# Performance work log

Measured on AMD Instinct MI355X. Metric: run time of the kernel, lower is better.

The kernel has to match this reference:

```python
import jax, jax.numpy as jnp
from jax import lax

D_MODEL = 1024
BATCH = 32
SEQ = 256
DEPTH = 2
DEC_BATCH = 2
DEC_SEQ = 2048
PAST_LEN = 256

GRID_W = 64
HEAD_DIM = 64
N_MOD = 9
D_FF = 2816
FFN_RES = 0.5
H_A = 8
NA_ROWS = 8
NA_COLS = 16
NA_KEY_COLS = 2 * NA_COLS
C_B = 512
CONV_W = 3
C_POOL = 512
POOL_WINDOWS = (2, 4, 8, 16)
N_POOL = 4
HQ_D = 8
HKV_D = 2
GQA_GROUP = HQ_D // HKV_D
ROPE_BASE = 10000.0
Q_BLOCK = 128
N_EVEN = (DEPTH + 1) // 2
N_ODD = DEPTH // 2
EVEN_IN = 3 * H_A * HEAD_DIM + 3 * C_B
EVEN_MIX = H_A * HEAD_DIM + C_B
ODD_IN = C_POOL + (HQ_D + 2 * HKV_D) * HEAD_DIM
ODD_MIX = C_POOL + HQ_D * HEAD_DIM
RMS_EPS = 1e-6
NEG_INF = -1e30


def rms_norm(x, g):
    xf = x.astype(jnp.float32)
    y = xf * lax.rsqrt(jnp.mean(xf * xf, axis=-1, keepdims=True) + RMS_EPS)
    return (y * g.astype(jnp.float32)).astype(x.dtype)


def modulate_norm(x, g, shift, scale):
    return rms_norm(x, g) * (1.0 + scale[:, None, :]) + shift[:, None, :]


def split_heads(t, n_heads):
    b, l, _ = t.shape
    return t.reshape(b, l, n_heads, HEAD_DIM).transpose(0, 2, 1, 3)


def merge_heads(t):
    b, h, l, d = t.shape
    return t.transpose(0, 2, 1, 3).reshape(b, l, h * d)


def swiglu(h, w1, w2):
    g, u = jnp.split(h @ w1, 2, axis=-1)
    return (jax.nn.silu(g) * u) @ w2


def axial_rope_tables(n_tokens):
    t = jnp.arange(n_tokens)
    row = (t // GRID_W).astype(jnp.float32)
    col = (t % GRID_W).astype(jnp.float32)
    n_freq = HEAD_DIM // 4
    inv = ROPE_BASE ** (-jnp.arange(n_freq, dtype=jnp.float32) / n_freq)
    ang = jnp.concatenate([row[:, None] * inv, col[:, None] * inv], axis=-1)
    return jnp.cos(ang), jnp.sin(ang)


def apply_rope(x, cos, sin):
    xr = x.astype(jnp.float32).reshape(*x.shape[:-1], HEAD_DIM // 2, 2)
    x0, x1 = xr[..., 0], xr[..., 1]
    out = jnp.stack([x0 * cos - x1 * sin, x0 * sin + x1 * cos], axis=-1)
    return out.reshape(x.shape).astype(x.dtype)


def dense_attention(q, k, v):
    b, hkv, g, lq, d = q.shape
    nb = lq // Q_BLOCK
    qb = q.reshape(b, hkv, g, nb, Q_BLOCK, d).transpose(3, 0, 1, 2, 4, 5)
    scale = HEAD_DIM ** -0.5

    def one_block(qi):
        s = jnp.einsum('bhgqd,bhkd->bhgqk', qi, k).astype(jnp.float32) * scale
        p = jax.nn.softmax(s, axis=-1).astype(v.dtype)
        return jnp.einsum('bhgqk,bhkd->bhgqd', p, v)

    o = lax.map(one_block, qb)
    return o.transpose(1, 2, 3, 0, 4, 5).reshape(b, hkv, g, lq, d)


def neighbourhood_attention(q, k, v, ck, cv, rpb):
    b, h, l, d = q.shape
    rows = l // GRID_W
    kr = min(NA_ROWS, rows)
    ncb = GRID_W // NA_COLS
    r = jnp.arange(rows)
    rs = jnp.clip(r - kr // 2, 0, rows - kr)
    rows_idx = rs[:, None] + jnp.arange(kr)[None, :]
    cq = jnp.arange(GRID_W).reshape(ncb, NA_COLS)
    cs_q = jnp.clip(cq - NA_COLS // 2, 0, GRID_W - NA_COLS)
    kb0 = jnp.clip(jnp.arange(ncb) * NA_COLS - NA_COLS // 2, 0, GRID_W - NA_KEY_COLS)
    cols_idx = kb0[:, None] + jnp.arange(NA_KEY_COLS)[None, :]
    kg = k.reshape(b, h, rows, GRID_W, d)
    vg = v.reshape(b, h, rows, GRID_W, d)
    ridx = rows_idx[:, None, :, None]
    cidx = cols_idx[None, :, None, :]
    kb = kg[:, :, ridx, cidx].reshape(b, h, rows, ncb, kr * NA_KEY_COLS, d)
    vb = vg[:, :, ridx, cidx].reshape(b, h, rows, ncb, kr * NA_KEY_COLS, d)
    kcol = cols_idx[:, None, :]
    valid = (kcol >= cs_q[..., None]) & (kcol < cs_q[..., None] + NA_COLS)
    col_off = jnp.clip(kcol - cq[..., None] + NA_COLS - 1, 0, 2 * NA_COLS - 2)
    row_off = rows_idx - r[:, None] + NA_ROWS - 1
    bias = rpb.astype(jnp.float32)[:, row_off[:, None, None, :, None], col_off[None, :, :, None, :]]
    bias = jnp.where(valid[None, None, :, :, None, :], bias, NEG_INF)
    bias = bias.reshape(h, rows, ncb, NA_COLS, kr * NA_KEY_COLS)
    qg = q.reshape(b, h, rows, ncb, NA_COLS, d)
    scale = HEAD_DIM ** -0.5
    s_loc = jnp.einsum('bhrjqd,bhrjkd->bhrjqk', qg, kb).astype(jnp.float32) * scale + bias[None]
    s_ctx = jnp.einsum('bhrjqd,bhkd->bhrjqk', qg, ck).astype(jnp.float32) * scale
    p = jax.nn.softmax(jnp.concatenate([s_loc, s_ctx], axis=-1), axis=-1).astype(v.dtype)
    n_loc = kr * NA_KEY_COLS
    o = (jnp.einsum('bhrjqk,bhrjkd->bhrjqd', p[..., :n_loc], vb)
         + jnp.einsum('bhrjqk,bhkd->bhrjqd', p[..., n_loc:], cv))
    return o.reshape(b, h, l, d)


def short_conv(x, w, bias):
    l = x.shape[1]
    pad = CONV_W // 2
    xp = jnp.pad(x, ((0, 0), (pad, CONV_W - 1 - pad), (0, 0)))
    y = xp[:, 0:l] * w[0]
    for j in range(1, CONV_W):
        y = y + xp[:, j:j + l] * w[j]
    return y + bias


def window_mean(csum, l, win):
    t = jnp.arange(l)
    lo = jnp.maximum(t - win // 2, 0)
    hi = jnp.minimum(t + win - win // 2, l)
    return (csum[:, hi] - csum[:, lo]) / (hi - lo).astype(jnp.float32)[None, :, None]


def even_mixer(h, w_in, rpb, conv_w, conv_b, w_out, ctx_kv):
    u = h @ w_in
    qa, ka, va, bg, cg, xb = jnp.split(u, 6, axis=-1)
    qa, ka, va = split_heads(qa, H_A), split_heads(ka, H_A), split_heads(va, H_A)
    if ctx_kv is None:
        a = dense_attention(qa[:, :, None], ka, va)[:, :, 0]
        new_kv = (ka, va)
    else:
        a = neighbourhood_attention(qa, ka, va, ctx_kv[0], ctx_kv[1], rpb)
        new_kv = None
    y_b = bg * short_conv(cg * xb, conv_w, conv_b)
    out = jnp.concatenate([merge_heads(a), y_b], axis=-1) @ w_out
    return out, new_kv


def odd_mixer(h, w_in, pool_w, pool_scale, q_norm, k_norm, w_out, ctx_kv):
    b, l, _ = h.shape
    u = h @ w_in
    uc, qd, kd, vd = jnp.split(u, [C_POOL, C_POOL + HQ_D * HEAD_DIM, C_POOL + (HQ_D + HKV_D) * HEAD_DIM], axis=-1)
    ug = uc.reshape(b, l, N_POOL, C_POOL // N_POOL)
    csum = jnp.concatenate([jnp.zeros_like(ug[:, :1], dtype=jnp.float32),
                            jnp.cumsum(ug.astype(jnp.float32), axis=1)], axis=1)
    pooled = jnp.stack([window_mean(csum[:, :, gi], l, w) for gi, w in enumerate(POOL_WINDOWS)], axis=2)
    pooled = (pooled - ug.astype(jnp.float32)).astype(h.dtype)
    yc = jnp.einsum('blgc,gce->blge', pooled, pool_w).reshape(b, l, C_POOL) * pool_scale
    q = rms_norm(split_heads(qd, HQ_D), q_norm)
    k = rms_norm(split_heads(kd, HKV_D), k_norm)
    v = split_heads(vd, HKV_D)
    if ctx_kv is None:
        k_all, v_all = k, v
        new_kv = (k, v)
    else:
        cos, sin = axial_rope_tables(l)
        q = apply_rope(q, cos, sin)
        k_all = jnp.concatenate([apply_rope(k, cos, sin), ctx_kv[0]], axis=2)
        v_all = jnp.concatenate([v, ctx_kv[1]], axis=2)
        new_kv = None
    o = dense_attention(q.reshape(b, HKV_D, GQA_GROUP, l, HEAD_DIM), k_all, v_all).reshape(b, HQ_D, l, HEAD_DIM)
    out = jnp.concatenate([yc, merge_heads(o)], axis=-1) @ w_out
    return out, new_kv


def trunk(x, cond, cache, mod_w, mod_b, norm_w, ffn_w1, ffn_w2,
          ev_w_in, ev_rpb, ev_conv_w, ev_conv_b, ev_w_out,
          od_w_in, od_pool_w, od_pool_scale, od_q_norm, od_k_norm, od_w_out):
    a_ks, a_vs, d_ks, d_vs = [], [], [], []
    for l in range(DEPTH):
        m = (jax.nn.silu(cond) @ mod_w[l] + mod_b[l]).reshape(cond.shape[0], N_MOD, D_MODEL)
        g = norm_w[l]
        hf = modulate_norm(x, g[0], m[:, 0], m[:, 1])
        x = x + FFN_RES * m[:, 2, None] * rms_norm(swiglu(hf, ffn_w1[l, 0], ffn_w2[l, 0]), g[1])
        hm = modulate_norm(x, g[2], m[:, 3], m[:, 4])
        i = l // 2
        if l % 2 == 0:
            ctx = None if cache is None else (cache[0][:, i], cache[1][:, i])
            out, kv = even_mixer(hm, ev_w_in[i], ev_rpb[i], ev_conv_w[i], ev_conv_b[i], ev_w_out[i], ctx)
            if kv is not None:
                a_ks.append(kv[0])
                a_vs.append(kv[1])
        else:
            ctx = None if cache is None else (cache[2][:, i], cache[3][:, i])
            out, kv = odd_mixer(hm, od_w_in[i], od_pool_w[i], od_pool_scale[i], od_q_norm[i], od_k_norm[i],
                                od_w_out[i], ctx)
            if kv is not None:
                d_ks.append(kv[0])
                d_vs.append(kv[1])
        x = x + m[:, 5, None] * rms_norm(out, g[3])
        hf = modulate_norm(x, g[4], m[:, 6], m[:, 7])
        x = x + FFN_RES * m[:, 8, None] * rms_norm(swiglu(hf, ffn_w1[l, 1], ffn_w2[l, 1]), g[5])
    return x, (a_ks, a_vs, d_ks, d_vs)


def setup_inputs(seed: int = 0) -> dict:
    key = jax.random.key(seed)
    ks = jax.random.split(key, 32)
    D = D_MODEL

    def nrm(k, shape, s):
        return jax.random.normal(k, shape, jnp.float32) * s

    return {
        "x_prompt": nrm(ks[0], (BATCH, SEQ, D), 1.0),
        "x_sample": nrm(ks[1], (DEC_BATCH, DEC_SEQ, D), 1.0),
        "cache_a_k": nrm(ks[2], (DEC_BATCH, N_EVEN, H_A, PAST_LEN, HEAD_DIM), 1.0),
        "cache_a_v": nrm(ks[3], (DEC_BATCH, N_EVEN, H_A, PAST_LEN, HEAD_DIM), 1.0),
        "cache_d_k": nrm(ks[4], (DEC_BATCH, N_ODD, HKV_D, PAST_LEN, HEAD_DIM), 1.0),
        "cache_d_v": nrm(ks[5], (DEC_BATCH, N_ODD, HKV_D, PAST_LEN, HEAD_DIM), 1.0),
        "c": nrm(ks[6], (DEC_BATCH, D), 1.0),
        "c_ctx": nrm(ks[7], (D,), 1.0),
        "mod_w": nrm(ks[8], (DEPTH, D, N_MOD * D), 0.5 * D ** -0.5),
        "mod_b": nrm(ks[9], (DEPTH, N_MOD * D), 0.01),
        "norm_w": 1.0 + nrm(ks[10], (DEPTH, 6, D), 0.05),
        "ffn_w1": nrm(ks[11], (DEPTH, 2, D, 2 * D_FF), D ** -0.5),
        "ffn_w2": nrm(ks[12], (DEPTH, 2, D_FF, D), D_FF ** -0.5),
        "ev_w_in": nrm(ks[13], (N_EVEN, D, EVEN_IN), D ** -0.5),
        "ev_rpb": nrm(ks[14], (N_EVEN, H_A, 2 * NA_ROWS - 1, 2 * NA_COLS - 1), 0.1),
        "ev_conv_w": nrm(ks[15], (N_EVEN, CONV_W, C_B), CONV_W ** -0.5),
        "ev_conv_b": nrm(ks[16], (N_EVEN, C_B), 0.01),
        "ev_w_out": nrm(ks[17], (N_EVEN, EVEN_MIX, D), EVEN_MIX ** -0.5),
        "od_w_in": nrm(ks[18], (N_ODD, D, ODD_IN), D ** -0.5),
        "od_pool_w": nrm(ks[19], (N_ODD, N_POOL, C_POOL // N_POOL, C_POOL // N_POOL), (C_POOL // N_POOL) ** -0.5),
        "od_pool_scale": 1.0 + nrm(ks[20], (N_ODD, C_POOL), 0.05),
        "od_q_norm": 1.0 + nrm(ks[21], (N_ODD, HEAD_DIM), 0.05),
        "od_k_norm": 1.0 + nrm(ks[22], (N_ODD, HEAD_DIM), 0.05),
        "od_w_out": nrm(ks[23], (N_ODD, ODD_MIX, D), ODD_MIX ** -0.5),
    }


def reference(x_prompt, x_sample, cache_a_k, cache_a_v, cache_d_k, cache_d_v, c, c_ctx,
              mod_w, mod_b, norm_w, ffn_w1, ffn_w2,
              ev_w_in, ev_rpb, ev_conv_w, ev_conv_b, ev_w_out,
              od_w_in, od_pool_w, od_pool_scale, od_q_norm, od_k_norm, od_w_out):
# ... rest of the reference not shown
```

## Files before the change

kernel.hip:

```cpp
#include <hip/hip_runtime.h>
#include <hip/hip_cooperative_groups.h>
#include <cstdio>
namespace cg = cooperative_groups;

typedef unsigned short u16;
using bf16x8 = __attribute__((ext_vector_type(8))) short;
using s16x4  = __attribute__((ext_vector_type(4))) short;
using f32x16 = __attribute__((ext_vector_type(16))) float;
#define DI __device__ __forceinline__
#define MFMA(a, b, c) __builtin_amdgcn_mfma_f32_32x32x16_bf16((a), (b), (c), 0, 0, 0)

constexpr int MTOK = 12288;
constexpr int MPR  = 8192;
constexpr int DM   = 1024;
constexpr int DFF  = 2816;
constexpr int NTHR = 512;
constexpr int LDS_BYTES = 131072;
constexpr int SROW = 72;

constexpr size_t OFF_SAK = 12582912, OFF_SAV = 16777216, OFF_SDK = 20971520, OFF_SDV = 22020096;

struct P {
  const float *x_prompt, *x_sample, *cache_a_k, *cache_a_v, *cache_d_k, *cache_d_v, *c, *c_ctx;
  const float *mod_w, *mod_b, *norm_w, *ffn_w1, *ffn_w2, *ev_w_in, *ev_rpb, *ev_conv_w, *ev_conv_b, *ev_w_out;
  const float *od_w_in, *od_pool_w, *od_pool_scale, *od_q_norm, *od_k_norm, *od_w_out;
  float* out;
  u16 *W1T, *W2T, *EVIN, *EVOUT, *ODIN, *ODOUT, *POOLW, *CAK, *CAVT, *CDK, *CDVT, *H, *ACTU, *VT, *KF;
  float *MOD, *X, *T;
  unsigned* BAR;
};
struct PA {
  const float* in[24];
  float* out;
  char* ws;
};
constexpr size_t al256(size_t b) { return (b + 255) & ~(size_t)255; }
constexpr size_t WO_W1T = 0;
constexpr size_t WO_W2T = WO_W1T + al256((size_t)4 * 5632 * 1024 * 2);
constexpr size_t WO_EVIN = WO_W2T + al256((size_t)4 * 1024 * 2816 * 2);
constexpr size_t WO_EVOUT = WO_EVIN + al256((size_t)3072 * 1024 * 2);
constexpr size_t WO_ODIN = WO_EVOUT + al256((size_t)1024 * 1024 * 2);
constexpr size_t WO_ODOUT = WO_ODIN + al256((size_t)1280 * 1024 * 2);
constexpr size_t WO_POOLW = WO_ODOUT + al256((size_t)1024 * 1024 * 2);
constexpr size_t WO_CAK = WO_POOLW + al256((size_t)512 * 512 * 2);
constexpr size_t WO_CAVT = WO_CAK + al256((size_t)262144 * 2);
constexpr size_t WO_CDK = WO_CAVT + al256((size_t)262144 * 2);
constexpr size_t WO_CDVT = WO_CDK + al256((size_t)65536 * 2);
constexpr size_t WO_H = WO_CDVT + al256((size_t)65536 * 2);
constexpr size_t WO_ACTU = WO_H + al256((size_t)12288 * 1024 * 2);
constexpr size_t WO_VT = WO_ACTU + al256((size_t)12288 * 3072 * 2);
constexpr size_t WO_MOD = WO_VT + al256((size_t)512 * 12288 * 2);
constexpr size_t WO_X = WO_MOD + al256((size_t)2 * 3 * 9216 * 4);
constexpr size_t WO_T = WO_X + al256((size_t)12288 * 1024 * 4);
constexpr size_t WO_BAR = WO_T + al256((size_t)12288 * 1024 * 4);
constexpr size_t WO_KF = WO_BAR + al256((size_t)3456 * 4);
constexpr size_t WO_END = WO_KF + al256((size_t)512 * 12288 * 2);

DI u16 f2bf(float x) { unsigned u = __float_as_uint(x); u += 0x7fffu + ((u >> 16) & 1u); return (u16)(u >> 16); }
DI float bf2f(u16 v) { return __uint_as_float(((unsigned)v) << 16); }
DI unsigned pack2(float a, float b) { unsigned r; asm("v_cvt_pk_bf16_f32 %0, %1, %2" : "=v"(r) : "v"(a), "v"(b)); return r; }
DI float wave_sum(float v) {
#pragma unroll
  for (int o = 32; o > 0; o >>= 1) v += __shfl_xor(v, o);
  return v;
}
DI float bflo(unsigned u) { return __uint_as_float(u << 16); }
DI float bfhi(unsigned u) { return __uint_as_float(u & 0xffff0000u); }

__device__ void mod_item(const P& p, int it, char* smem, int tidx) {
  float* sS = (float*)smem;
  float* red = sS + 3072;
  const int tid = tidx;
  const int l = it / 144, n0 = (it % 144) * 64;
  for (int i = tid; i < 3072; i += 256) {
    int r = i >> 10, k = i & 1023;
    float v = r == 0 ? p.c_ctx[k] : p.c[(r - 1) * 1024 + k];
    sS[i] = v / (1.f + expf(-v));
  }
  __syncthreads();
  const int kq = tid >> 4, cq = tid & 15;
  const float* w = p.mod_w + (size_t)l * 1024 * 9216 + (size_t)(kq * 64) * 9216 + n0 + cq * 4;
  float a00 = 0, a01 = 0, a02 = 0, a03 = 0, a10 = 0, a11 = 0, a12 = 0, a13 = 0, a20 = 0, a21 = 0, a22 = 0, a23 = 0;
#pragma unroll 1
  for (int k0 = 0; k0 < 64; k0 += 8) {
    float4 wv[8];
#pragma unroll
    for (int k = 0; k < 8; ++k) wv[k] = *(const float4*)(w + (size_t)(k0 + k) * 9216);
#pragma unroll
    for (int k = 0; k < 8; ++k) {
// ... 49 lines not shown
      const float* sp = cur.src + (size_t)(cur.k0 + r) * cur.N + cur.n0 + c4;
#pragma unroll
      for (int q = 0; q < 8; ++q) v[q] = *(const float4*)(sp + (size_t)(8 * q) * cur.N);
    }
    for (; tp < N_TR / 2; tp += G) {
      float* tpp = tl + r * 129 + c4;
#pragma unroll
      for (int q = 0; q < 8; ++q) { tpp[q * 8 * 129] = v[q].x; tpp[q * 8 * 129 + 1] = v[q].y; tpp[q * 8 * 129 + 2] = v[q].z; tpp[q * 8 * 129 + 3] = v[q].w; }
      __syncthreads();
      const TrItem me = cur;
      if (tp + G < N_TR / 2) {
        cur = tr_decode(p, 2 * (tp + G) + half);
        const float* sp = cur.src + (size_t)(cur.k0 + r) * cur.N + cur.n0 + c4;
#pragma unroll
        for (int q = 0; q < 8; ++q) v[q] = *(const float4*)(sp + (size_t)(8 * q) * cur.N);
      }
#pragma unroll
      for (int q = 0; q < 4; ++q) {
        int nn = (tid >> 3) + 32 * q, kc = tid & 7;
        int n = me.n0 + nn, nd = n;
        if (me.perm) nd = n < DFF ? ((n >> 5) * 64 + (n & 31)) : ((((n - DFF) >> 5) * 64) + 32 + ((n - DFF) & 31));
        const float* t = tl + (kc * 8) * 129 + nn;
        uint4 o;
        o.x = pack2(t[0], t[129]); o.y = pack2(t[258], t[387]); o.z = pack2(t[516], t[645]); o.w = pack2(t[774], t[903]);
        *(uint4*)(me.dst + (size_t)nd * me.Kd + me.k0 + kc * 8) = o;
      }
      __syncthreads();
    }
  }
  for (int pi = bid; pi < N_CC / 2; pi += G) {
    const int idx = 2 * pi + half;
    {
      int e0 = idx * 2048 + tid * 8;
#pragma unroll
      for (int j = 0; j < 8; ++j) {
        int e = e0 + j;
        if (e < 589824 && (e < 262144 || e >= 524288)) {
          const bool isA = e < 262144; const int q = isA ? e : e - 524288;
          const int x = q & 7, ln = (q >> 3) & 63, sub = (q >> 9) & 3, T = (q >> 11) & 7, bh = q >> 14;
          const int key = T * 32 + (ln & 31), d = sub * 16 + (ln >> 5) * 8 + x;
          const float v = (isA ? p.cache_a_k : p.cache_d_k)[(bh * 256 + key) * 64 + d];
          (isA ? p.CAK : p.CDK)[q] = f2bf(v);
        } else if (e < 655360) {
          const bool isA = e < 524288; const int q = isA ? e - 262144 : e - 589824;
          const int x = q & 7, ln = (q >> 3) & 63, sub = (q >> 9) & 3, T = (q >> 11) & 7, bh = q >> 14;
          const int dim = (sub >> 1) * 32 + (ln & 31), key = T * 32 + 16 * (sub & 1) + 8 * (x >> 2) + 4 * (ln >> 5) + (x & 3);
          const float v = (isA ? p.cache_a_v : p.cache_d_v)[(bh * 256 + key) * 64 + dim];
          (isA ? p.CAVT : p.CDVT)[q] = f2bf(v);
        }
        else { int q = e - 655360; int n = q >> 9, k = q & 511; if ((n >> 7) != (k >> 7)) p.POOLW[q] = 0; }
      }
    }
  }
}

template <int RMODE>
__device__ void r_phase(const P& p, bool first_unused, bool hasT_unused, const float* gT, const float* modg, int gate_idx, float gscale,
                        bool writeH, const float* g2, const float* modn, int shift_idx, int scale_idx, float* xdst, int gw, int W, int tidx) {
  const int lane = tidx & 63;
  constexpr bool first = RMODE == 0, hasT = RMODE != 0;
  constexpr int NR = 6;
  for (int t0 = gw; t0 < MTOK; t0 += NR * W) {
    float4 xf[NR][4];
    uint2 xq[NR][4], tq[NR][4];
#pragma unroll
    for (int r = 0; r < NR; ++r) {
      const int t = t0 + r * W;
// ... 45 lines not shown
        if (RMODE == 2) {
#pragma unroll
          for (int j = 0; j < 4; ++j) *(float4*)(xdst + (size_t)t * DM + lane * 4 + 256 * j) = x[j];
        } else {
#pragma unroll
          for (int j = 0; j < 4; ++j) {
            uint2 o; o.x = pack2(x[j].x, x[j].y); o.y = pack2(x[j].z, x[j].w);
            *(uint2*)((u16*)xdst + (size_t)t * DM + lane * 4 + 256 * j) = o;
          }
          float ss = 0.f;
#pragma unroll
          for (int j = 0; j < 4; ++j) ss += x[j].x * x[j].x + x[j].y * x[j].y + x[j].z * x[j].z + x[j].w * x[j].w;
          ss = wave_sum(ss);
          const float r2 = rsqrtf(ss * (1.f / 1024.f) + 1e-6f);
          const float* sh = modn + ci * 9216 + shift_idx * 1024;
          const float* sc = modn + ci * 9216 + scale_idx * 1024;
#pragma unroll
          for (int j = 0; j < 4; ++j) {
            int c = lane * 4 + 256 * j;
            float4 g4 = *(const float4*)(g2 + c), s4 = *(const float4*)(sc + c), h4 = *(const float4*)(sh + c);
            float h0 = x[j].x * r2 * g4.x * (1.f + s4.x) + h4.x;
            float h1 = x[j].y * r2 * g4.y * (1.f + s4.y) + h4.y;
            float h2 = x[j].z * r2 * g4.z * (1.f + s4.z) + h4.z;
            float h3 = x[j].w * r2 * g4.w * (1.f + s4.w) + h4.w;
            uint2 o; o.x = pack2(h0, h1); o.y = pack2(h2, h3);
            *(uint2*)(p.H + (size_t)t * DM + c) = o;
          }
        }
      }
    }
  }
}

enum { EPI_SWIGLU = 0, EPI_F32 = 1, EPI_EVIN = 2, EPI_ODIN = 3, EPI_POOL = 4 };
using f32x4 = __attribute__((ext_vector_type(4))) float;

DI int lds_byte2(int r, int c) {
  int st = (r >> 4) * 2 + (c >> 5), ob = (r & 15) * 64 + (c & 31) * 2;
  return st * 1024 + (ob ^ (((ob >> 9) & 1) << 5));
}
DI void stage_rc2(int b, int& R, int& C) {
  int st = b >> 10, sb = b & 1023, swz = sb ^ (((sb >> 9) & 1) << 5);
  R = (st >> 1) * 16 + (swz >> 6);
  C = (st & 1) * 32 + ((swz & 63) >> 1);
}
#define WAIT_V0() asm volatile("s_waitcnt vmcnt(0)" ::: "memory")

#define LDS_RD4(a, b, c, d, addr, o0, o1, o2, o3) asm volatile( \
    "ds_read_b128 %0, %4 offset:%5\n\tds_read_b128 %1, %4 offset:%6\n\tds_read_b128 %2, %4 offset:%7\n\tds_read_b128 %3, %4 offset:%8\n\ts_waitcnt lgkmcnt(0)" \
    : "=&v"(a), "=&v"(b), "=&v"(c), "=&v"(d) : "v"(addr), "n"(o0), "n"(o1), "n"(o2), "n"(o3) : "memory")
template <int EPI, int MF, bool TAIL = false>
__device__ __forceinline__ void gemm_phase(const P& p, const u16* __restrict__ A, const u16* __restrict__ Bt, int K,
                                           int nMT, int nNT, void* outp, int ldc, char* smem, int vbid, int G, int tidx, int tlimit = 1 << 30, int tbase = 0) {
  constexpr int TILE_B = 32768, STAGE_B = 65536;
  const int wid = __builtin_amdgcn_readfirstlane(tidx >> 6), lane = tidx & 63, wr = wid >> 2, wc = wid & 3, fr = lane & 15, fq = lane >> 4;
  int sOff0;
  { int R, C; stage_rc2(wid * 1024 + lane * 16, R, C); sOff0 = R * K + C; }
  const unsigned sOffB = (unsigned)sOff0 * 2u;
  const int aOff0 = lds_byte2(wr * (16 * MF) + fr, fq * 8);
  const int bOff0 = lds_byte2(wc * 64 + fr, fq * 8);
  const int ntiles = TAIL ? tlimit : min(nMT * nNT, tlimit), nt = K >> 6;
#define GLDS_STAGE(AB, BB, buf, kt) do { _Pragma("unroll") for (int i = 0; i < 4; ++i) { \
      if (wid + 8 * i < 4 * MF) __builtin_amdgcn_global_load_lds((const unsigned*)((const char*)((AB) + (size_t)(i * 64) * K + (kt) * 64) + sOffB), (unsigned*)(smem + (buf) * STAGE_B + wid * 1024 + i * 8192), 16, 0, 0); \
      __builtin_amdgcn_global_load_lds((const unsigned*)((const char*)((BB) + (size_t)(i * 64) * K + (kt) * 64) + sOffB), (unsigned*)(smem + (buf) * STAGE_B + TILE_B + wid * 1024 + i * 8192), 16, 0, 0); } } while (0)
#define TILE_COORDS(T, BR, BC) do { const int ts_ = TAIL ? tbase + ((T) >> 1) : (T); \
      const int grp_ = ts_ / (8 * nNT), r2_ = ts_ - grp_ * 8 * nNT; \
      BR = (grp_ * 8 + (r2_ & 7)) * (TAIL ? 192 : 32 * MF) + (TAIL ? ((T) & 1) * 96 : 0); BC = (r2_ >> 3) * 256; } while (0)
  if (vbid < ntiles) {
    int br_, bc_; TILE_COORDS(vbid, br_, bc_);
    GLDS_STAGE(A + (size_t)br_ * K, Bt + (size_t)bc_ * K, 0, 0);
  }
  for (int tile = vbid; tile < ntiles; tile += G) {
    int brow, bcol; TILE_COORDS(tile, brow, bcol);
    const u16* Ab = A + (size_t)brow * K;
    const u16* Bb = Bt + (size_t)bcol * K;
    f32x4 acc[MF][4];
#pragma unroll
    for (int m = 0; m < MF; ++m)
#pragma unroll
      for (int n = 0; n < 4; ++n) { acc[m][n][0] = 0.f; acc[m][n][1] = 0.f; acc[m][n][2] = 0.f; acc[m][n][3] = 0.f; }
#define LDS_RD(dst, base, off) asm volatile("ds_read_b128 %0, %1 offset:%2" : "=v"(dst) : "v"(base), "n"(off))
    bf16x8 A0[MF], B0[4], A1[MF], B1[4];
    const unsigned lbase = (unsigned)(size_t)(smem);
    WAIT_V0(); __syncthreads();
    if (nt > 1) GLDS_STAGE(Ab, Bb, 1, 1);
    asm volatile("s_waitcnt lgkmcnt(0)" ::: "memory");
// ... 15 lines not shown
      __builtin_amdgcn_sched_barrier(0);
#pragma unroll
      for (int m = 0; m < MF; ++m) {
        if (m == 0) asm volatile("s_waitcnt lgkmcnt(%5)" : "+v"(A0[0]), "+v"(B0[0]), "+v"(B0[1]), "+v"(B0[2]), "+v"(B0[3]) : "n"(4 + MF + MF - 1));
        else asm volatile("s_waitcnt lgkmcnt(%1)" : "+v"(A0[m]) : "n"(4 + MF + MF - 1 - m));
#pragma unroll
        for (int n = 0; n < 4; ++n) acc[m][n] = __builtin_amdgcn_mfma_f32_16x16x32_bf16(A0[m], B0[n], acc[m][n], 0, 0, 0);
        __builtin_amdgcn_sched_barrier(0);
      }
      if (MF == 3) asm volatile("s_waitcnt lgkmcnt(0)" : "+v"(A1[0]), "+v"(A1[1]), "+v"(A1[MF - 1]), "+v"(B1[0]), "+v"(B1[1]), "+v"(B1[2]), "+v"(B1[3]));
      else if (MF == 6) asm volatile("s_waitcnt lgkmcnt(0)" : "+v"(A1[0]), "+v"(A1[1]), "+v"(A1[2]), "+v"(A1[3]), "+v"(A1[4]), "+v"(A1[MF - 1]), "+v"(B1[0]), "+v"(B1[1]), "+v"(B1[2]), "+v"(B1[3]));
      else asm volatile("s_waitcnt lgkmcnt(0)" : "+v"(A1[0]), "+v"(A1[1]), "+v"(A1[2]), "+v"(A1[3]), "+v"(A1[4]), "+v"(A1[5]), "+v"(A1[MF - 2]), "+v"(A1[MF - 1]), "+v"(B1[0]), "+v"(B1[1]), "+v"(B1[2]), "+v"(B1[3]));
      WAIT_V0(); __syncthreads();
      if (t + 2 < nt) { GLDS_STAGE(Ab, Bb, cur, t + 2); }
      else if (t + 1 == nt && tile + G < ntiles) {
        int br_, bc_; TILE_COORDS(tile + G, br_, bc_);
        GLDS_STAGE(A + (size_t)br_ * K, Bt + (size_t)bc_ * K, 0, 0);
      }
      if (t + 1 < nt) {
#pragma unroll
        for (int n = 0; n < 4; ++n) LDS_RD(B0[n], lbn, n * 2048);
#pragma unroll
        for (int m = 0; m < MF; ++m) LDS_RD(A0[m], lan, m * 2048);
      }
      __builtin_amdgcn_sched_barrier(0);
#pragma unroll
      for (int m = 0; m < MF; ++m) {
#pragma unroll
        for (int n = 0; n < 4; ++n) acc[m][n] = __builtin_amdgcn_mfma_f32_16x16x32_bf16(A1[m], B1[n], acc[m][n], 0, 0, 0);
      }
      __builtin_amdgcn_sched_barrier(0);
    }
#undef LDS_RD
    int le = lane; asm volatile("" : "+v"(le));
    const int fre = le & 15, fqe = le >> 4;
    float* Ew = (float*)(smem + STAGE_B + wid * 4352);
    const int r0 = brow + wr * (16 * MF), c0 = bcol + wc * 64;
    constexpr int vlo = (EPI == EPI_EVIN) ? 1024 : 1152, vhi = (EPI == EPI_EVIN) ? 1536 : 1280;
    const bool isV = (EPI == EPI_EVIN || EPI == EPI_ODIN) && c0 >= vlo && c0 < vhi;
    float* sbase = nullptr; int hd = 0, nh = 8;
    if (EPI == EPI_EVIN) {
      if (c0 >= 512 && c0 < 1024) { sbase = p.out + OFF_SAK; hd = (c0 - 512) >> 6; }
      else if (c0 >= 1024 && c0 < 1536) { sbase = p.out + OFF_SAV; hd = (c0 - 1024) >> 6; }
    } else if (EPI == EPI_ODIN) {
      nh = 2;
      if (c0 >= 1152 && c0 < 1280) { sbase = p.out + OFF_SDV; hd = (c0 - 1152) >> 6; }
    }
    const int c4 = (le & 15) * 4;
    float4 psc = make_float4(1.f, 1.f, 1.f, 1.f);
    if (EPI == EPI_POOL) psc = *(const float4*)(p.od_pool_scale + c0 + c4);
    constexpr int ESZ = 2;
    char* orow = (EPI == EPI_SWIGLU)
        ? (char*)outp + ((size_t)(r0 + (le >> 3)) * ldc + (c0 >> 1) + (le & 7) * 4) * 2
        : (char*)outp + ((size_t)(r0 + (le >> 4)) * ldc + c0 + c4) * ESZ;
    const size_t rstride = (size_t)ldc * ESZ;
#pragma unroll
    for (int m = 0; m < MF; ++m) {
      asm volatile("" : "+v"(orow));
      const int rm = r0 + m * 16;
      float* srow = (sbase && rm < MPR) ? sbase + ((size_t)((rm >> 8) * nh + hd) * 256 + (rm & 255) + (le >> 4)) * 64 + c4 : nullptr;
      if (EPI == EPI_EVIN || EPI == EPI_ODIN) {
        if (isV) {
          const int t0 = rm + fqe * 4, kk16 = t0 & 15;
          u16* vb = p.VT + ((size_t)(((c0 - vlo) >> 6) * 384 + (t0 >> 5)) * 4 + ((t0 >> 4) & 1)) * 512 + (((kk16 >> 2) & 1) * 32) * 8 + (kk16 >> 3) * 4;
#pragma unroll
          for (int n = 0; n < 4; ++n) {
            const int dim = n * 16 + fre;
            uint2 o; o.x = pack2(acc[m][n][0], acc[m][n][1]); o.y = pack2(acc[m][n][2], acc[m][n][3]);
            *(uint2*)(vb + (dim >> 5) * 1024 + (dim & 31) * 8) = o;
          }
// ... 320 lines not shown
#define XB_TMO      128
#define XB_XCNT(j)  (256  + 64 * (j))
#define XB_XSUB(j)  (1280 + 64 * (j))
#define XB_XGEN(j)  (2304 + 64 * (j))
#define XB_TOP      3328
#define XB_TOPGEN   3392
#define XCD_BAR_WORDS 3456
#define XB_SPIN_CAP (1u << 20)
#define LAS __attribute__((address_space(3)))
DI unsigned xb_ld(unsigned* p)              { return __hip_atomic_load(p, __ATOMIC_RELAXED, __HIP_MEMORY_SCOPE_AGENT); }
DI unsigned xb_add(unsigned* p, unsigned v) { return __hip_atomic_fetch_add(p, v, __ATOMIC_RELAXED, __HIP_MEMORY_SCOPE_AGENT); }
DI unsigned xb_xcc_id() { return (unsigned)__builtin_amdgcn_s_getreg((3 << 11) | 20) & 0xFu; }
#define XB_SPIN(cond, bar) do { unsigned _sp = 0; while (cond) { __builtin_amdgcn_s_sleep(1); \
    if ((++_sp & 255u) == 0u) { if (xb_ld(&(bar)[XB_TMO])) break; if (_sp > XB_SPIN_CAP) { atomicAdd(&(bar)[XB_TMO], 1u); break; } } } } while (0)
struct XcdBarrier { unsigned* bar; unsigned x; volatile LAS unsigned* st; };
DI XcdBarrier xcd_barrier_post(unsigned* bar, volatile LAS unsigned* st) {
  XcdBarrier b; b.bar = bar; b.x = xb_xcc_id(); b.st = st;
  if (threadIdx.x == 0) (void)xb_add(&bar[XB_XCNT(b.x)], 1u);
  return b;
}
DI void xcd_barrier_complete(unsigned* bar, unsigned x, unsigned& nloc, unsigned& nx) {
  const unsigned G = gridDim.x * gridDim.y * gridDim.z;
  unsigned sum, cnt, mine, sp = 0u;
  for (;;) {
    sum = 0u; cnt = 0u; mine = 0u;
#pragma unroll
    for (unsigned j = 0; j < 16; ++j) { const unsigned c = xb_ld(&bar[XB_XCNT(j)]); sum += c; cnt += (c > 0u) ? 1u : 0u; mine = (j == x) ? c : mine; }
    if (sum == G) break;
    __builtin_amdgcn_s_sleep(1);
    if ((++sp & 255u) == 0u) { if (xb_ld(&bar[XB_TMO])) break; if (sp > XB_SPIN_CAP) { atomicAdd(&bar[XB_TMO], 1u); break; } }
  }
  nloc = mine > 0u ? mine : 1u; nx = cnt > 0u ? cnt : 1u;
}
DI void xcd_barrier(const XcdBarrier& b) {
  asm volatile("s_waitcnt vmcnt(0)" ::: "memory");
  __syncthreads();
  if (threadIdx.x == 0) {
    unsigned* bar = b.bar;
    __builtin_amdgcn_s_waitcnt(0);
    unsigned nloc = b.st[0], nx = b.st[1];
    if (nloc == 0u) { xcd_barrier_complete(bar, b.x, nloc, nx); b.st[0] = nloc; b.st[1] = nx; }
    const unsigned old = xb_add(&bar[XB_XSUB(b.x)], 1u);
    const unsigned gen = old / nloc;
    if (old + 1u == (gen + 1u) * nloc) {
      __builtin_amdgcn_fence(__ATOMIC_RELEASE, "agent");
      asm volatile("s_waitcnt vmcnt(0)" ::: "memory");
      const unsigned og = xb_add(&bar[XB_TOP], 1u);
      const unsigned tg = og / nx;
      if (og + 1u == (tg + 1u) * nx) xb_add(&bar[XB_TOPGEN], 1u);
      else XB_SPIN(xb_ld(&bar[XB_TOPGEN]) == tg, bar);
      __builtin_amdgcn_fence(__ATOMIC_ACQUIRE, "agent");
      xb_add(&bar[XB_XGEN(b.x)], 1u);
      asm volatile("s_waitcnt vmcnt(0)" ::: "memory");
    } else {
      XB_SPIN(xb_ld(&bar[XB_XGEN(b.x)]) == gen, bar);
      __builtin_amdgcn_fence(__ATOMIC_ACQUIRE, "agent");
      asm volatile("s_waitcnt vmcnt(0)" ::: "memory");
    }
  }
  __syncthreads();
}

constexpr int N_PHASES = 22;
#define GRID_SYNC() xcd_barrier(xb)

#define LOADP() PAK pa = pak0; asm volatile("" : "+s"(pa)); P p; \
    p.x_prompt = pa->in[0]; p.x_sample = pa->in[1]; p.cache_a_k = pa->in[2]; p.cache_a_v = pa->in[3]; p.cache_d_k = pa->in[4]; p.cache_d_v = pa->in[5]; \
    p.c = pa->in[6]; p.c_ctx = pa->in[7]; p.mod_w = pa->in[8]; p.mod_b = pa->in[9]; p.norm_w = pa->in[10]; p.ffn_w1 = pa->in[11]; p.ffn_w2 = pa->in[12]; \
    p.ev_w_in = pa->in[13]; p.ev_rpb = pa->in[14]; p.ev_conv_w = pa->in[15]; p.ev_conv_b = pa->in[16]; p.ev_w_out = pa->in[17]; \
    p.od_w_in = pa->in[18]; p.od_pool_w = pa->in[19]; p.od_pool_scale = pa->in[20]; p.od_q_norm = pa->in[21]; p.od_k_norm = pa->in[22]; p.od_w_out = pa->in[23]; \
    p.out = pa->out; \
    { char* ws = pa->ws; \
      p.W1T = (u16*)(ws + WO_W1T); p.W2T = (u16*)(ws + WO_W2T); p.EVIN = (u16*)(ws + WO_EVIN); p.EVOUT = (u16*)(ws + WO_EVOUT); \
      p.ODIN = (u16*)(ws + WO_ODIN); p.ODOUT = (u16*)(ws + WO_ODOUT); p.POOLW = (u16*)(ws + WO_POOLW); \
      p.CAK = (u16*)(ws + WO_CAK); p.CAVT = (u16*)(ws + WO_CAVT); p.CDK = (u16*)(ws + WO_CDK); p.CDVT = (u16*)(ws + WO_CDVT); \
      p.H = (u16*)(ws + WO_H); p.ACTU = (u16*)(ws + WO_ACTU); p.VT = (u16*)(ws + WO_VT); \
      p.MOD = (float*)(ws + WO_MOD); p.X = (float*)(ws + WO_X); p.T = (float*)(ws + WO_T); p.BAR = (unsigned*)(ws + WO_BAR); p.KF = (u16*)(ws + WO_KF); }
typedef const __attribute__((address_space(4))) PA* PAK;
__global__ void __launch_bounds__(NTHR, 2) mega(PA pa_unused, int ph0, int ph1) {
  __shared__ __attribute__((aligned(1024))) char smem[LDS_BYTES];
  __shared__ uint4 xb_words;
  cg::grid_group grid = cg::this_grid();
  if (ph1 == 0x7fffffff) grid.sync();
  if (threadIdx.x == 0) xb_words = make_uint4(0u, 0u, 0u, 0u);
  __syncthreads();
  const PAK pak0 = (PAK)__builtin_amdgcn_kernarg_segment_ptr();
  const XcdBarrier xb = xcd_barrier_post((unsigned*)(pak0->ws + WO_BAR), (volatile LAS unsigned*)&xb_words);
  const int G = gridDim.x, bid = blockIdx.x;
  const int vbid = (G & 7) ? bid : ((bid & 7) * (G >> 3) + (bid >> 3));
  const int W = G * (NTHR / 64);
#ifndef REPMASK
#define REPMASK 0u
#endif
  for (int ph = ph0; ph < ph1; ++ph) {
   const int nrep = ((REPMASK >> ph) & 1u) ? 2 : 1;
   for (int rep = 0; rep < nrep; ++rep) {
    if (rep) { GRID_SYNC(); }
    int tidx = threadIdx.x;
    asm volatile("" : "+v"(tidx));
    const int gw = vbid * (NTHR / 64) + __builtin_amdgcn_readfirstlane(tidx >> 6);
    if (ph == 0) {
      LOADP();
      prep_phase(p, smem, bid, G, tidx);
    } else if (ph == 21) {
      LOADP();
      r_phase<2>(p, false, true, p.norm_w + 11 * DM, p.MOD + 3 * 9216, 8, 0.5f, false, nullptr, nullptr, 0, 0, p.out, gw, W, tidx);
    } else {
      const int q = ph - 1;
      const int l = q / 10, s = q % 10;
#define NWMOD() const float* nw = p.norm_w + l * 6 * DM; const float* modl = p.MOD + l * 3 * 9216
      if (s == 3 || s == 7 || (s == 0 && l == 1)) {
        LOADP(); NWMOD();
        const float* gT = s == 0 ? p.norm_w + 5 * DM : (s == 3 ? nw + DM : nw + 3 * DM);
        const float* mg = s == 0 ? p.MOD : modl;
        const int gate = s == 0 ? 8 : (s == 3 ? 2 : 5);
        const float gs = s == 7 ? 1.0f : 0.5f;
        const float* g2 = s == 0 ? nw : (s == 3 ? nw + 2 * DM : nw + 4 * DM);
        const int shi = s == 0 ? 0 : (s == 3 ? 3 : 6);
        r_phase<1>(p, false, true, gT, mg, gate, gs, true, g2, modl, shi, shi + 1, p.X, gw, W, tidx);
      } else
      switch (s) {
        case 0: { LOADP(); NWMOD();
          r_phase<0>(p, true, false, nullptr, nullptr, 0, 0.f, true, nw, modl, 0, 1, p.X, gw, W, tidx);
        } break;
        case 1: case 8: { LOADP();
          const int f = s == 1 ? 0 : 1;
          const u16* w1 = p.W1T + (size_t)(l * 2 + f) * 5632 * 1024;
          gemm_phase<EPI_SWIGLU, 6>(p, p.H, w1, 1024, 64, 22, p.ACTU, DFF, smem, vbid, G, tidx, 1280);
          gemm_phase<EPI_SWIGLU, 3, true>(p, p.H, w1, 1024, 64, 22, p.ACTU, DFF, smem, vbid, G, tidx, 256, 1280);
        } break;
        case 2: case 9: case 6: { LOADP();
          const u16* A_ = s == 6 ? p.H : p.ACTU;
          const u16* B_ = s == 6 ? (l == 0 ? p.EVOUT : p.ODOUT) : p.W2T + (size_t)(l * 2 + (s == 2 ? 0 : 1)) * 1024 * 2816;
          gemm_phase<EPI_F32, 6>(p, A_, B_, s == 6 ? 1024 : DFF, 64, 4, p.T, DM, smem, vbid, G, tidx);
        } break;
        case 4: { LOADP();
          if (l == 0) gemm_phase<EPI_EVIN, 6>(p, p.H, p.EVIN, 1024, 64, 12, p.ACTU, 3072, smem, vbid, G, tidx);
          else {
            gemm_phase<EPI_ODIN, 6>(p, p.H, p.ODIN, 1024, 64, 5, p.ACTU, 1280, smem, vbid, G, tidx, 256);
            gemm_phase<EPI_ODIN, 3, true>(p, p.H, p.ODIN, 1024, 64, 5, p.ACTU, 1280, smem, vbid, G, tidx, 128, 256);
            GRID_SYNC();
            mix_odd_a(p, gw, W, tidx);
          }
        } break;
        case 5: { LOADP();
          if (l == 0) mix_even(p, gw, W, tidx);
          else {
            gemm_phase<EPI_POOL, 3>(p, (const u16*)p.T, p.POOLW, 512, 128, 2, p.H, DM, smem, vbid, G, tidx);
            mix_odd_b(p, gw, W, tidx, smem);
          }
        } break;
      }
    }
   }
    if (ph + 1 < ph1) { GRID_SYNC(); }
#ifdef EXTRA_SYNCS
    if (ph == 1) { for (int es = 0; es < EXTRA_SYNCS; ++es) { GRID_SYNC(); } }
#endif
  }
}

extern "C" void kernel_launch(void* const* d_in, const int* in_sizes, int n_in, void* d_out, int out_size,
                              void* d_ws, size_t ws_size, hipStream_t stream) {
  static int grid_blocks = 0;
  if (!grid_blocks) {
    int dev = 0, cus = 0, per_cu = 0;
    hipGetDevice(&dev);
    hipDeviceGetAttribute(&cus, hipDeviceAttributeMultiprocessorCount, dev);
    hipOccupancyMaxActiveBlocksPerMultiprocessor(&per_cu, mega, NTHR, 0);
    if (per_cu > 1) per_cu = 1;
    if (per_cu < 1) per_cu = 1;
    grid_blocks = cus * per_cu;
  }
  PA p{};
  for (int i = 0; i < 24; ++i) p.in[i] = (const float*)d_in[i];
  p.out = (float*)d_out;
  p.ws = (char*)d_ws;
  if (WO_END > ws_size) { fprintf(stderr, "workspace too small: need %zu have %zu\n", (size_t)WO_END, ws_size); return; }
  (void)hipMemsetAsync(p.ws + WO_BAR, 0, (size_t)XCD_BAR_WORDS * 4, stream);
  int ph0 = 0, ph1 = N_PHASES;
  void* args[] = { &p, &ph0, &ph1 };
  hipError_t e = hipLaunchCooperativeKernel((void*)mega, dim3(grid_blocks), dim3(NTHR), args, 0, stream);
  if (e != hipSuccess) fprintf(stderr, "cooperative launch failed: %s (grid %d)\n", hipGetErrorString(e), grid_blocks);
}
```

Measured before the change: 1.605 ms.

## Fuse residual-add and sandwich RMSNorm into output GEMM epilogue with cross-block row exchange

The separate residual/RMSNorm phases (r_phase<1>, r_phase<2>) are removed. Their work moves into a new EPI_RES epilogue of the down-projection and output-projection GEMMs. Per-row sum-of-squares partials from the four column tiles are exchanged through a global XCH buffer, with per-row-tile atomic counters spin-waited by the blocks. This cuts the phase count from 22 to 16, which removes grid barriers and the fp32 T round trip, and the residual X is now stored as bf16. In exchange it relies on all four column-tile blocks of a row tile being co-resident, so a spin wait (with a timeout break) could deadlock or silently produce wrong norms. It also reduces residual precision to bf16.

```diff
diff --git a/kernel.hip b/kernel.hip
--- a/kernel.hip
+++ b/kernel.hip
@@ -28,6 +28,7 @@
   u16 *W1T, *W2T, *EVIN, *EVOUT, *ODIN, *ODOUT, *POOLW, *CAK, *CAVT, *CDK, *CDVT, *H, *ACTU, *VT, *KF;
   float *MOD, *X, *T;
   unsigned* BAR;
+  float* XCH;
 };
 struct PA {
   const float* in[24];
@@ -53,8 +54,9 @@
 constexpr size_t WO_X = WO_MOD + al256((size_t)2 * 3 * 9216 * 4);
 constexpr size_t WO_T = WO_X + al256((size_t)12288 * 1024 * 4);
 constexpr size_t WO_BAR = WO_T + al256((size_t)12288 * 1024 * 4);
-constexpr size_t WO_KF = WO_BAR + al256((size_t)3456 * 4);
-constexpr size_t WO_END = WO_KF + al256((size_t)512 * 12288 * 2);
+constexpr size_t WO_KF = WO_BAR + al256((size_t)(3456 + 2048) * 4);
+constexpr size_t WO_XCH = WO_KF + al256((size_t)512 * 12288 * 2);
+constexpr size_t WO_END = WO_XCH + al256((size_t)2 * 12288 * 4 * 4);
 
 DI u16 f2bf(float x) { unsigned u = __float_as_uint(x); u += 0x7fffu + ((u >> 16) & 1u); return (u16)(u >> 16); }
 DI float bf2f(u16 v) { return __uint_as_float(((unsigned)v) << 16); }
@@ -170,7 +172,7 @@
     const int idx = 2 * pi + half;
     {
       int e0 = idx * 2048 + tid * 8;
-#pragma unroll
+#pragma unroll 1
       for (int j = 0; j < 8; ++j) {
         int e = e0 + j;
         if (e < 589824 && (e < 262144 || e >= 524288)) {
@@ -282,7 +284,8 @@
   }
 }
 
-enum { EPI_SWIGLU = 0, EPI_F32 = 1, EPI_EVIN = 2, EPI_ODIN = 3, EPI_POOL = 4 };
+enum { EPI_SWIGLU = 0, EPI_F32 = 1, EPI_EVIN = 2, EPI_ODIN = 3, EPI_POOL = 4, EPI_RES = 5 };
+struct ResArgs { const float* gT; const float* modg; const float* g2; const float* modn; int gate; int shi; float gs; int kuse; int fin; };
 using f32x4 = __attribute__((ext_vector_type(4))) float;
 
 DI int lds_byte2(int r, int c) {
@@ -301,7 +304,7 @@
     : "=&v"(a), "=&v"(b), "=&v"(c), "=&v"(d) : "v"(addr), "n"(o0), "n"(o1), "n"(o2), "n"(o3) : "memory")
 template <int EPI, int MF, bool TAIL = false>
 __device__ __forceinline__ void gemm_phase(const P& p, const u16* __restrict__ A, const u16* __restrict__ Bt, int K,
-                                           int nMT, int nNT, void* outp, int ldc, char* smem, int vbid, int G, int tidx, int tlimit = 1 << 30, int tbase = 0) {
+                                           int nMT, int nNT, void* outp, int ldc, char* smem, int vbid, int G, int tidx, int tlimit = 1 << 30, int tbase = 0, ResArgs ra = ResArgs{}) {
   constexpr int TILE_B = 32768, STAGE_B = 65536;
   const int wid = __builtin_amdgcn_readfirstlane(tidx >> 6), lane = tidx & 63, wr = wid >> 2, wc = wid & 3, fr = lane & 15, fq = lane >> 4;
   int sOff0;
@@ -383,10 +386,110 @@
       __builtin_amdgcn_sched_barrier(0);
     }
 #undef LDS_RD
-    int le = lane; asm volatile("" : "+v"(le));
+    unsigned zl_ = 0u; asm volatile("" : "+v"(zl_));
+    const int le = (int)__builtin_amdgcn_mbcnt_hi(~0u, __builtin_amdgcn_mbcnt_lo(~0u, zl_));
     const int fre = le & 15, fqe = le >> 4;
     float* Ew = (float*)(smem + STAGE_B + wid * 4352);
     const int r0 = brow + wr * (16 * MF), c0 = bcol + wc * 64;
+    if (EPI == EPI_RES) {
+      const int te = wid * 64 + le;
+      float* rp = (float*)(smem + STAGE_B + 8 * 4352);
+      float* rstat = rp + 192 * 4;
+      const int mt = brow / 192, ntl = bcol >> 8;
+      unsigned* flag = p.BAR + 3456 + mt * 32;
+      const unsigned target = 4u * (unsigned)(ra.kuse + 1);
+      float* xch0 = p.XCH + (size_t)brow * 4;
+      float* xch1 = p.XCH + (size_t)(12288 + brow) * 4;
+#define XCH_ST(ptr, v) __hip_atomic_store((ptr), (v), __ATOMIC_RELAXED, __HIP_MEMORY_SCOPE_AGENT)
+#define XCH_LD(ptr) __hip_atomic_load((ptr), __ATOMIC_RELAXED, __HIP_MEMORY_SCOPE_AGENT)
+#define ROW_EXCHANGE(FL) do { \
+        asm volatile("s_waitcnt vmcnt(0)" ::: "memory"); \
+        __syncthreads(); \
+        if (te == 0) { \
+          (void)__hip_atomic_fetch_add((FL), 1u, __ATOMIC_RELAXED, __HIP_MEMORY_SCOPE_AGENT); \
+          unsigned sp_ = 0; \
+          while (__hip_atomic_load((FL), __ATOMIC_RELAXED, __HIP_MEMORY_SCOPE_AGENT) < target) { __builtin_amdgcn_s_sleep(1); if (++sp_ > (1u << 22)) break; } \
+        } \
+        __syncthreads(); } while (0)
+#pragma unroll
+      for (int m = 0; m < MF; ++m)
+#pragma unroll
+        for (int j = 0; j < 4; ++j) {
+          float s = acc[m][0][j] * acc[m][0][j] + acc[m][1][j] * acc[m][1][j] + acc[m][2][j] * acc[m][2][j] + acc[m][3][j] * acc[m][3][j];
+          s += __shfl_xor(s, 1); s += __shfl_xor(s, 2); s += __shfl_xor(s, 4); s += __shfl_xor(s, 8);
+          if (fre == 0) rp[(wr * 96 + m * 16 + fqe * 4 + j) * 4 + wc] = s;
+        }
+      __syncthreads();
+      if (te < 192) XCH_ST(xch0 + te * 4 + ntl, rp[te * 4] + rp[te * 4 + 1] + rp[te * 4 + 2] + rp[te * 4 + 3]);
+      ROW_EXCHANGE(flag);
+      if (te < 192) { const float qs = XCH_LD(xch0 + te * 4) + XCH_LD(xch0 + te * 4 + 1) + XCH_LD(xch0 + te * 4 + 2) + XCH_LD(xch0 + te * 4 + 3); rstat[te] = rsqrtf(qs * (1.f / 1024.f) + 1e-6f) * ra.gs; }
+      __syncthreads();
+      const int c4 = (le & 15) * 4;
+      const float4 gT4 = *(const float4*)(ra.gT + c0 + c4);
+      u16* X16 = (u16*)p.X;
+      float4 xn[MF][4];
+#pragma unroll
+      for (int m = 0; m < MF; ++m) {
+        const int rm = r0 + m * 16;
+        const int ci = rm < MPR ? 0 : 1 + ((rm - MPR) >> 11);
+        const float4 mg4 = *(const float4*)(ra.modg + ci * 9216 + ra.gate * 1024 + c0 + c4);
+#pragma unroll
+        for (int n = 0; n < 4; ++n)
+#pragma unroll
+          for (int j = 0; j < 4; ++j) Ew[(fqe * 4 + j) * 68 + n * 16 + fre] = acc[m][n][j];
+        f32x4 q0, q1, q2, q3;
+        LDS_RD4(q0, q1, q2, q3, (unsigned)(size_t)(Ew + (le >> 4) * 68 + c4), 0, 1088, 2176, 3264);
+#pragma unroll
+        for (int ps = 0; ps < 4; ++ps) {
+          const f32x4 qv = ps == 0 ? q0 : (ps == 1 ? q1 : (ps == 2 ? q2 : q3));
+          const int rl = wr * 96 + m * 16 + (le >> 4) + 4 * ps;
+          const size_t ro = (size_t)(brow + rl) * DM + c0 + c4;
+          const float rs = rstat[rl];
+          const uint2 xq = *(const uint2*)(X16 + ro);
+          float4 y;
+          y.x = bflo(xq.x) + mg4.x * (qv[0] * rs * gT4.x); y.y = bfhi(xq.x) + mg4.y * (qv[1] * rs * gT4.y);
+          y.z = bflo(xq.y) + mg4.z * (qv[2] * rs * gT4.z); y.w = bfhi(xq.y) + mg4.w * (qv[3] * rs * gT4.w);
+          xn[m][ps] = y;
+          if (ra.fin) { *(float4*)(p.out + ro) = y; }
+          else {
+            uint2 o; o.x = pack2(y.x, y.y); o.y = pack2(y.z, y.w);
+            *(uint2*)(X16 + ro) = o;
+            float s = y.x * y.x + y.y * y.y + y.z * y.z + y.w * y.w;
+            s += __shfl_xor(s, 1); s += __shfl_xor(s, 2); s += __shfl_xor(s, 4); s += __shfl_xor(s, 8);
+            if ((le & 15) == 0) rp[rl * 4 + wc] = s;
+          }
+        }
+      }
+      if (!ra.fin) {
+        __syncthreads();
+        if (te < 192) XCH_ST(xch1 + te * 4 + ntl, rp[te * 4] + rp[te * 4 + 1] + rp[te * 4 + 2] + rp[te * 4 + 3]);
+        ROW_EXCHANGE(flag + 16);
+        if (te < 192) { const float qs = XCH_LD(xch1 + te * 4) + XCH_LD(xch1 + te * 4 + 1) + XCH_LD(xch1 + te * 4 + 2) + XCH_LD(xch1 + te * 4 + 3); rstat[te] = rsqrtf(qs * (1.f / 1024.f) + 1e-6f); }
+        __syncthreads();
+        const float4 g24 = *(const float4*)(ra.g2 + c0 + c4);
+#pragma unroll
+        for (int m = 0; m < MF; ++m) {
+          const int rm = r0 + m * 16;
+          const int ci = rm < MPR ? 0 : 1 + ((rm - MPR) >> 11);
+          const float4 sh4 = *(const float4*)(ra.modn + ci * 9216 + ra.shi * 1024 + c0 + c4);
+          const float4 sc4 = *(const float4*)(ra.modn + ci * 9216 + (ra.shi + 1) * 1024 + c0 + c4);
+#pragma unroll
+          for (int ps = 0; ps < 4; ++ps) {
+            const int rl = wr * 96 + m * 16 + (le >> 4) + 4 * ps;
+            const float r2 = rstat[rl];
+            const float4 y = xn[m][ps];
+            uint2 o;
+            o.x = pack2(y.x * r2 * g24.x * (1.f + sc4.x) + sh4.x, y.y * r2 * g24.y * (1.f + sc4.y) + sh4.y);
+            o.y = pack2(y.z * r2 * g24.z * (1.f + sc4.z) + sh4.z, y.w * r2 * g24.w * (1.f + sc4.w) + sh4.w);
+            *(uint2*)(p.H + (size_t)(brow + rl) * DM + c0 + c4) = o;
+          }
+        }
+      }
+#undef ROW_EXCHANGE
+#undef XCH_ST
+#undef XCH_LD
+      continue;
+    }
     constexpr int vlo = (EPI == EPI_EVIN) ? 1024 : 1152, vhi = (EPI == EPI_EVIN) ? 1536 : 1280;
     const bool isV = (EPI == EPI_EVIN || EPI == EPI_ODIN) && c0 >= vlo && c0 < vhi;
     float* sbase = nullptr; int hd = 0, nh = 8;
@@ -773,10 +876,10 @@
   }
   nloc = mine > 0u ? mine : 1u; nx = cnt > 0u ? cnt : 1u;
 }
-DI void xcd_barrier(const XcdBarrier& b) {
+DI void xcd_barrier(const XcdBarrier& b, bool leader) {
   asm volatile("s_waitcnt vmcnt(0)" ::: "memory");
   __syncthreads();
-  if (threadIdx.x == 0) {
+  if (leader) {
     unsigned* bar = b.bar;
     __builtin_amdgcn_s_waitcnt(0);
     unsigned nloc = b.st[0], nx = b.st[1];
@@ -802,10 +905,13 @@
   __syncthreads();
 }
 
-constexpr int N_PHASES = 22;
-#define GRID_SYNC() xcd_barrier(xb)
-
-#define LOADP() PAK pa = pak0; asm volatile("" : "+s"(pa)); P p; \
+constexpr int N_PHASES = 16;
+#define GRID_SYNC() xcd_barrier(xb, wave_s == 0 && __builtin_amdgcn_mbcnt_hi(~0u, __builtin_amdgcn_mbcnt_lo(~0u, 0u)) == 0u)
+
+#define LOADP() unsigned zop = 0u; asm volatile("" : "+v"(zop)); \
+    const int tidx = wave_s * 64 + (int)__builtin_amdgcn_mbcnt_hi(~0u, __builtin_amdgcn_mbcnt_lo(~0u, zop)); \
+    const int gw = vbid * (NTHR / 64) + wave_s; \
+    PAK pa = pak0; asm volatile("" : "+s"(pa)); P p; \
     p.x_prompt = pa->in[0]; p.x_sample = pa->in[1]; p.cache_a_k = pa->in[2]; p.cache_a_v = pa->in[3]; p.cache_d_k = pa->in[4]; p.cache_d_v = pa->in[5]; \
     p.c = pa->in[6]; p.c_ctx = pa->in[7]; p.mod_w = pa->in[8]; p.mod_b = pa->in[9]; p.norm_w = pa->in[10]; p.ffn_w1 = pa->in[11]; p.ffn_w2 = pa->in[12]; \
     p.ev_w_in = pa->in[13]; p.ev_rpb = pa->in[14]; p.ev_conv_w = pa->in[15]; p.ev_conv_b = pa->in[16]; p.ev_w_out = pa->in[17]; \
@@ -816,11 +922,12 @@
       p.ODIN = (u16*)(ws + WO_ODIN); p.ODOUT = (u16*)(ws + WO_ODOUT); p.POOLW = (u16*)(ws + WO_POOLW); \
       p.CAK = (u16*)(ws + WO_CAK); p.CAVT = (u16*)(ws + WO_CAVT); p.CDK = (u16*)(ws + WO_CDK); p.CDVT = (u16*)(ws + WO_CDVT); \
       p.H = (u16*)(ws + WO_H); p.ACTU = (u16*)(ws + WO_ACTU); p.VT = (u16*)(ws + WO_VT); \
-      p.MOD = (float*)(ws + WO_MOD); p.X = (float*)(ws + WO_X); p.T = (float*)(ws + WO_T); p.BAR = (unsigned*)(ws + WO_BAR); p.KF = (u16*)(ws + WO_KF); }
+      p.MOD = (float*)(ws + WO_MOD); p.X = (float*)(ws + WO_X); p.T = (float*)(ws + WO_T); p.BAR = (unsigned*)(ws + WO_BAR); p.KF = (u16*)(ws + WO_KF); p.XCH = (float*)(ws + WO_XCH); }
 typedef const __attribute__((address_space(4))) PA* PAK;
 __global__ void __launch_bounds__(NTHR, 2) mega(PA pa_unused, int ph0, int ph1) {
   __shared__ __attribute__((aligned(1024))) char smem[LDS_BYTES];
   __shared__ uint4 xb_words;
+  const int wave_s = __builtin_amdgcn_readfirstlane((int)(threadIdx.x >> 6));
   cg::grid_group grid = cg::this_grid();
   if (ph1 == 0x7fffffff) grid.sync();
   if (threadIdx.x == 0) xb_words = make_uint4(0u, 0u, 0u, 0u);
@@ -837,45 +944,37 @@
    const int nrep = ((REPMASK >> ph) & 1u) ? 2 : 1;
    for (int rep = 0; rep < nrep; ++rep) {
     if (rep) { GRID_SYNC(); }
-    int tidx = threadIdx.x;
-    asm volatile("" : "+v"(tidx));
-    const int gw = vbid * (NTHR / 64) + __builtin_amdgcn_readfirstlane(tidx >> 6);
     if (ph == 0) {
       LOADP();
       prep_phase(p, smem, bid, G, tidx);
-    } else if (ph == 21) {
+    } else if (ph == 1) {
       LOADP();
-      r_phase<2>(p, false, true, p.norm_w + 11 * DM, p.MOD + 3 * 9216, 8, 0.5f, false, nullptr, nullptr, 0, 0, p.out, gw, W, tidx);
+      r_phase<0>(p, true, false, nullptr, nullptr, 0, 0.f, true, p.norm_w, p.MOD, 0, 1, p.X, gw, W, tidx);
     } else {
-      const int q = ph - 1;
-      const int l = q / 10, s = q % 10;
+      const int q = ph - 2;
+      const int l = q / 7, s = q % 7;
 #define NWMOD() const float* nw = p.norm_w + l * 6 * DM; const float* modl = p.MOD + l * 3 * 9216
-      if (s == 3 || s == 7 || (s == 0 && l == 1)) {
-        LOADP(); NWMOD();
-        const float* gT = s == 0 ? p.norm_w + 5 * DM : (s == 3 ? nw + DM : nw + 3 * DM);
-        const float* mg = s == 0 ? p.MOD : modl;
-        const int gate = s == 0 ? 8 : (s == 3 ? 2 : 5);
-        const float gs = s == 7 ? 1.0f : 0.5f;
-        const float* g2 = s == 0 ? nw : (s == 3 ? nw + 2 * DM : nw + 4 * DM);
-        const int shi = s == 0 ? 0 : (s == 3 ? 3 : 6);
-        r_phase<1>(p, false, true, gT, mg, gate, gs, true, g2, modl, shi, shi + 1, p.X, gw, W, tidx);
-      } else
       switch (s) {
-        case 0: { LOADP(); NWMOD();
-          r_phase<0>(p, true, false, nullptr, nullptr, 0, 0.f, true, nw, modl, 0, 1, p.X, gw, W, tidx);
-        } break;
-        case 1: case 8: { LOADP();
-          const int f = s == 1 ? 0 : 1;
+        case 0: case 5: { LOADP();
+          const int f = s == 0 ? 0 : 1;
           const u16* w1 = p.W1T + (size_t)(l * 2 + f) * 5632 * 1024;
           gemm_phase<EPI_SWIGLU, 6>(p, p.H, w1, 1024, 64, 22, p.ACTU, DFF, smem, vbid, G, tidx, 1280);
           gemm_phase<EPI_SWIGLU, 3, true>(p, p.H, w1, 1024, 64, 22, p.ACTU, DFF, smem, vbid, G, tidx, 256, 1280);
         } break;
-        case 2: case 9: case 6: { LOADP();
-          const u16* A_ = s == 6 ? p.H : p.ACTU;
-          const u16* B_ = s == 6 ? (l == 0 ? p.EVOUT : p.ODOUT) : p.W2T + (size_t)(l * 2 + (s == 2 ? 0 : 1)) * 1024 * 2816;
-          gemm_phase<EPI_F32, 6>(p, A_, B_, s == 6 ? 1024 : DFF, 64, 4, p.T, DM, smem, vbid, G, tidx);
+        case 1: case 4: case 6: { LOADP(); NWMOD();
+          const u16* A_ = s == 4 ? p.H : p.ACTU;
+          const u16* B_ = s == 4 ? (l == 0 ? p.EVOUT : p.ODOUT) : p.W2T + (size_t)(l * 2 + (s == 1 ? 0 : 1)) * 1024 * 2816;
+          ResArgs ra;
+          ra.gT = nw + (s == 1 ? 1 : (s == 4 ? 3 : 5)) * DM;
+          ra.modg = modl; ra.gate = s == 1 ? 2 : (s == 4 ? 5 : 8); ra.gs = s == 4 ? 1.0f : 0.5f;
+          ra.fin = (s == 6 && l == 1) ? 1 : 0;
+          ra.g2 = s == 1 ? nw + 2 * DM : (s == 4 ? nw + 4 * DM : p.norm_w + 6 * DM);
+          ra.modn = s == 6 ? p.MOD + 3 * 9216 : modl;
+          ra.shi = s == 1 ? 3 : (s == 4 ? 6 : 0);
+          ra.kuse = 3 * l + (s == 1 ? 0 : (s == 4 ? 1 : 2));
+          gemm_phase<EPI_RES, 6>(p, A_, B_, s == 4 ? 1024 : DFF, 64, 4, nullptr, DM, smem, vbid, G, tidx, 1 << 30, 0, ra);
         } break;
-        case 4: { LOADP();
+        case 2: { LOADP();
           if (l == 0) gemm_phase<EPI_EVIN, 6>(p, p.H, p.EVIN, 1024, 64, 12, p.ACTU, 3072, smem, vbid, G, tidx);
           else {
             gemm_phase<EPI_ODIN, 6>(p, p.H, p.ODIN, 1024, 64, 5, p.ACTU, 1280, smem, vbid, G, tidx, 256);
@@ -884,7 +983,7 @@
             mix_odd_a(p, gw, W, tidx);
           }
         } break;
-        case 5: { LOADP();
+        case 3: { LOADP();
           if (l == 0) mix_even(p, gw, W, tidx);
           else {
             gemm_phase<EPI_POOL, 3>(p, (const u16*)p.T, p.POOLW, 512, 128, 2, p.H, DM, smem, vbid, G, tidx);
@@ -918,7 +1017,7 @@
   p.out = (float*)d_out;
   p.ws = (char*)d_ws;
   if (WO_END > ws_size) { fprintf(stderr, "workspace too small: need %zu have %zu\n", (size_t)WO_END, ws_size); return; }
-  (void)hipMemsetAsync(p.ws + WO_BAR, 0, (size_t)XCD_BAR_WORDS * 4, stream);
+  (void)hipMemsetAsync(p.ws + WO_BAR, 0, (size_t)(XCD_BAR_WORDS + 2048) * 4, stream);
   int ph0 = 0, ph1 = N_PHASES;
   void* args[] = { &p, &ph0, &ph1 };
   hipError_t e = hipLaunchCooperativeKernel((void*)mega, dim3(grid_blocks), dim3(NTHR), args, 0, stream);
```

Result: faster. 1.555 ms (-3.1%).
